# Optimization experiments

Hardware: AMD Instinct MI355X
Metric: run time of the kernel (lower is better)

The kernel has to match this reference:

```python
"""Bidirectional hybrid encoder block: parallel differential-attention and multi-head latent attention branches, each with a SiLU gate path, merged by input-dependent per-channel sigmoid gates and one output projection.

Inputs:
  x          (BATCH, SEQ, D_MODEL) float32 residual stream
  positions  (BATCH, SEQ) int32 token positions (used by ALiBi distances and the decoupled rotary key)
  per-layer parameters stacked along a leading DEPTH axis, plus the final RMSNorm gain.
Output:
  (BATCH, SEQ, D_MODEL)
"""
import math
import jax, jax.numpy as jnp
from jax import lax
import numpy as np

D_MODEL = 2048
BATCH = 4
SEQ = 4096
DEPTH = 1

A_HEADS = 8
A_HEAD_DIM = 64
A_V_DIM = 2 * A_HEAD_DIM
A_WIDTH = A_HEADS * A_V_DIM
B_HEADS = 8
B_Q_LORA = 512
B_KV_LORA = 512
B_NOPE = 128
B_ROPE = 64
B_V_DIM = 128
B_WIDTH = B_HEADS * B_V_DIM
N_BRANCH = 2

ROPE_THETA = 10000.0
NORM_EPS = 1e-6
SUBLN_EPS = 1e-5
Q_BLOCK = 128

A_Q_COLS = A_HEADS * 2 * A_HEAD_DIM
A_K_COLS = A_HEADS * 2 * A_HEAD_DIM
A_V_COLS = A_WIDTH
A_G_COLS = A_WIDTH
B_CQ_COLS = B_Q_LORA
B_CKV_COLS = B_KV_LORA
B_KR_COLS = B_ROPE
B_G_COLS = B_WIDTH
MERGE_COLS = N_BRANCH * D_MODEL
_SIZES = [A_Q_COLS, A_K_COLS, A_V_COLS, A_G_COLS, B_CQ_COLS, B_CKV_COLS, B_KR_COLS, B_G_COLS, MERGE_COLS]
IN_COLS = sum(_SIZES)
SPLIT_POINTS = [int(v) for v in np.cumsum(_SIZES)[:-1]]


def _rmsnorm(x, g, eps=NORM_EPS):
    xf = x.astype(jnp.float32)
    y = xf * lax.rsqrt(jnp.mean(xf * xf, axis=-1, keepdims=True) + eps)
    return y.astype(x.dtype) * g


def _lambda_init(layer_idx):
    return 0.8 - 0.6 * math.exp(-0.3 * layer_idx)


def _alibi_slopes(n_heads):
    return jnp.asarray([2.0 ** (-8.0 * (h + 1) / n_heads) for h in range(n_heads)], dtype=jnp.float32)


def _rope_cos_sin(pos):
    half = B_ROPE // 2
    inv = ROPE_THETA ** (-jnp.arange(half, dtype=jnp.float32) / half)
    ang = pos.astype(jnp.float32)[..., None] * inv
    return jnp.cos(ang), jnp.sin(ang)


def _apply_rope(t, cos, sin):
    half = t.shape[-1] // 2
    t1 = t[..., :half].astype(jnp.float32)
    t2 = t[..., half:].astype(jnp.float32)
    out = jnp.concatenate([t1 * cos - t2 * sin, t1 * sin + t2 * cos], axis=-1)
    return out.astype(t.dtype)


def _to_blocks(t):
    b, s = t.shape[0], t.shape[1]
    nb = s // Q_BLOCK
    return t.reshape(b, nb, Q_BLOCK, *t.shape[2:]).swapaxes(0, 1)


def _from_blocks(t):
    nb, b = t.shape[0], t.shape[1]
    return t.swapaxes(0, 1).reshape(b, nb * Q_BLOCK, *t.shape[3:])


def _diff_attention(q1, q2, k1, k2, v, pos_f, lam, slopes):
    scale = A_HEAD_DIM ** -0.5

    def one_block(args):
        qb1, qb2, pb = args
        dist = jnp.abs(pb[:, :, None] - pos_f[:, None, :])
        bias = -slopes[None, :, None, None] * dist[:, None]
        s1 = jnp.einsum('bqhd,bkhd->bhqk', qb1, k1).astype(jnp.float32) * scale + bias
        s2 = jnp.einsum('bqhd,bkhd->bhqk', qb2, k2).astype(jnp.float32) * scale + bias
        p = jax.nn.softmax(s1, axis=-1) - lam * jax.nn.softmax(s2, axis=-1)
        return jnp.einsum('bhqk,bkhe->bqhe', p.astype(v.dtype), v)

    out = lax.map(one_block, (_to_blocks(q1), _to_blocks(q2), _to_blocks(pos_f)))
    return _from_blocks(out)


def _mla_attention(q_nope, q_rope, k_nope, k_rope, v):
    scale = (B_NOPE + B_ROPE) ** -0.5

    def one_block(args):
        qn, qr = args
        s = (jnp.einsum('bqhd,bkhd->bhqk', qn, k_nope)
             + jnp.einsum('bqhr,bkr->bhqk', qr, k_rope)).astype(jnp.float32) * scale
        p = jax.nn.softmax(s, axis=-1)
        return jnp.einsum('bhqk,bkhe->bqhe', p.astype(v.dtype), v)

    out = lax.map(one_block, (_to_blocks(q_nope), _to_blocks(q_rope)))
    return _from_blocks(out)


def setup_inputs(seed: int = 0) -> dict:
    key = jax.random.key(seed)
    ks = jax.random.split(key, 20)
    f32 = jnp.float32
    nrm = lambda k, shape, fan_in: jax.random.normal(k, shape, f32) * (fan_in ** -0.5)
    gain = lambda k, shape: 1.0 + 0.02 * jax.random.normal(k, shape, f32)
    x = jax.random.normal(ks[0], (BATCH, SEQ, D_MODEL), f32)
    offsets = jax.random.randint(ks[1], (BATCH, 1), 0, 1024, dtype=jnp.int32)
    positions = (jnp.arange(SEQ, dtype=jnp.int32)[None, :] + offsets).astype(jnp.int32)
    return {
        "x": x,
        "positions": positions,
        "norm_g": gain(ks[2], (DEPTH, D_MODEL)),
        "w_in": nrm(ks[3], (DEPTH, D_MODEL, IN_COLS), D_MODEL),
        "lam_q1": 0.1 * jax.random.normal(ks[4], (DEPTH, A_HEAD_DIM), f32),
        "lam_k1": 0.1 * jax.random.normal(ks[5], (DEPTH, A_HEAD_DIM), f32),
        "lam_q2": 0.1 * jax.random.normal(ks[6], (DEPTH, A_HEAD_DIM), f32),
        "lam_k2": 0.1 * jax.random.normal(ks[7], (DEPTH, A_HEAD_DIM), f32),
        "a_subln_g": gain(ks[8], (DEPTH, A_V_DIM)),
        "w_oa": nrm(ks[9], (DEPTH, A_WIDTH, D_MODEL), A_WIDTH),
        "q_norm_g": gain(ks[10], (DEPTH, B_Q_LORA)),
        "w_uq": nrm(ks[11], (DEPTH, B_Q_LORA, B_HEADS * (B_NOPE + B_ROPE)), B_Q_LORA),
        "kv_norm_g": gain(ks[12], (DEPTH, B_KV_LORA)),
        "w_ukv": nrm(ks[13], (DEPTH, B_KV_LORA, B_HEADS * (B_NOPE + B_V_DIM)), B_KV_LORA),
        "w_ob": nrm(ks[14], (DEPTH, B_WIDTH, D_MODEL), B_WIDTH),
        "w_out": nrm(ks[15], (DEPTH, D_MODEL, D_MODEL), D_MODEL),
        "final_g": gain(ks[16], (D_MODEL,)),
    }


def reference(x, positions, norm_g, w_in, lam_q1, lam_k1, lam_q2, lam_k2, a_subln_g, w_oa,
              q_norm_g, w_uq, kv_norm_g, w_ukv, w_ob, w_out, final_g):
    b, s, _ = x.shape
    pos_f = positions.astype(jnp.float32)
    slopes = _alibi_slopes(A_HEADS)
    cos, sin = _rope_cos_sin(positions)
    for layer in range(DEPTH):
        lam_init = _lambda_init(layer)
        h = _rmsnorm(x, norm_g[layer])
        proj = h @ w_in[layer]
        aq, ak, av, ag, cq, ckv, kr, bg, mg = jnp.split(proj, SPLIT_POINTS, axis=-1)

        aq = aq.reshape(b, s, A_HEADS, 2, A_HEAD_DIM)
        ak = ak.reshape(b, s, A_HEADS, 2, A_HEAD_DIM)
        av = av.reshape(b, s, A_HEADS, A_V_DIM)
        lam = (jnp.exp(jnp.sum(lam_q1[layer].astype(jnp.float32) * lam_k1[layer].astype(jnp.float32)))
               - jnp.exp(jnp.sum(lam_q2[layer].astype(jnp.float32) * lam_k2[layer].astype(jnp.float32)))
               + lam_init)
        oa = _diff_attention(aq[..., 0, :], aq[..., 1, :], ak[..., 0, :], ak[..., 1, :], av,
                             pos_f, lam, slopes)
        oa = _rmsnorm(oa, a_subln_g[layer], SUBLN_EPS) * (1.0 - lam_init)
        ya = (oa.reshape(b, s, A_WIDTH) * jax.nn.silu(ag)) @ w_oa[layer]

        q = (_rmsnorm(cq, q_norm_g[layer]) @ w_uq[layer]).reshape(b, s, B_HEADS, B_NOPE + B_ROPE)
        kv = (_rmsnorm(ckv, kv_norm_g[layer]) @ w_ukv[layer]).reshape(b, s, B_HEADS, B_NOPE + B_V_DIM)
        q_nope, q_rope = q[..., :B_NOPE], q[..., B_NOPE:]
        k_nope, vb = kv[..., :B_NOPE], kv[..., B_NOPE:]
        q_rope = _apply_rope(q_rope, cos[:, :, None, :], sin[:, :, None, :])
        k_rope = _apply_rope(kr, cos, sin)
        ob = _mla_attention(q_nope, q_rope, k_nope, k_rope, vb)
        yb = (ob.reshape(b, s, B_WIDTH) * jax.nn.silu(bg)) @ w_ob[layer]

        ga, gb = jnp.split(mg, 2, axis=-1)
        merged = jax.nn.sigmoid(ga) * ya + jax.nn.sigmoid(gb) * yb
        x = x + merged @ w_out[layer]
    return _rmsnorm(x, final_g)
```

## Files before the change

kernel.hip:

```cpp
#include <hip/hip_runtime.h>
#include <cstdio>
#include <cstdint>

#define GAS __attribute__((address_space(1)))
#define LAS __attribute__((address_space(3)))
typedef unsigned short bf16;
typedef short bf16x8 __attribute__((ext_vector_type(8)));
typedef float f32x4 __attribute__((ext_vector_type(4)));
typedef float f32x2 __attribute__((ext_vector_type(2)));
typedef unsigned u32x4 __attribute__((ext_vector_type(4)));
typedef unsigned u32x2 __attribute__((ext_vector_type(2)));

#ifndef MK_N_LAUNCHES
#define MK_N_LAUNCHES 1
#endif
#ifndef REP_P0
#define REP_P0 1
#endif
#ifndef REP_P1
#define REP_P1 1
#endif
#ifndef REP_P2
#define REP_P2 1
#endif
// ... 496 lines not shown
#define PG8_SCHED __builtin_amdgcn_sched_barrier(0)
    Unit cur, nxt; int ui = 0;
    if (!S.next(0, cur)) return;
    f32x4 acc[2][2][4][2];
#pragma unroll
    for (int a = 0; a < 2; ++a)
#pragma unroll
        for (int b = 0; b < 2; ++b)
#pragma unroll
            for (int m = 0; m < 4; ++m)
#pragma unroll
                for (int n = 0; n < 2; ++n) acc[a][b][m][n] = (f32x4){0.f, 0.f, 0.f, 0.f};
    bf16x8 At[4][2], B0[2][2], B1[2][2];
    const char* cA = P.a(cur); const char* cB = P.b(cur);
    PG8_STAGE(PG8_SB(0, 0), cB, voffB); PG8_STAGE(PG8_SB(0, 1), cB + hstep, voffB); PG8_STAGE(PG8_SA(0, 0), cA, voffA); PG8_STAGE(PG8_SA(0, 1), cA + hstep, voffA);
    if (wr == 1) PG8_BAR;
    PG8_WAIT_V(2); PG8_BAR;
    PG8_STAGE(PG8_SB(1, 0), cB + kstep, voffB); PG8_STAGE(PG8_SA(1, 0), cA + kstep, voffA); PG8_STAGE(PG8_SB(1, 1), cB + hstep + kstep, voffB);
    PG8_WAIT_V(6); PG8_BAR;
    for (;;) {
        const bool has_next = S.next(ui + 1, nxt);
        const char* nA = has_next ? P.a(nxt) : cA; const char* nB = has_next ? P.b(nxt) : cB;
        for (int t = 0; t < nt; t += 2) {
            const bool last = (t == nt - 2);
            const char* a1 = cA + (size_t)(t + 1) * kstep;
            const char* a2 = last ? nA : cA + (size_t)(t + 2) * kstep; const char* b2 = last ? nB : cB + (size_t)(t + 2) * kstep;
            const char* a3 = a2 + kstep; const char* b3 = b2 + kstep;
            PG8_LDB(B0, 0, 0); PG8_LDB(B1, 0, 1); PG8_SCHED; PG8_LDA(At, 0, 0); PG8_STAGE(PG8_SA(1, 1), a1 + hstep, voffA);
            PG8_WAIT_V(8); PG8_WAIT_L(0); PG8_BAR; PG8_MMA(0, 0, At, B0); PG8_MMA(0, 1, At, B1); PG8_BAR; PG8_SCHED;
            PG8_LDA(At, 0, 1); PG8_STAGE(PG8_SB(0, 0), b2, voffB); PG8_STAGE(PG8_SB(0, 1), b2 + hstep, voffB); PG8_STAGE(PG8_SA(0, 0), a2, voffA);
            PG8_WAIT_V(8); PG8_WAIT_L(0); PG8_BAR; PG8_MMA(1, 0, At, B0); PG8_MMA(1, 1, At, B1); PG8_BAR; PG8_SCHED;
            PG8_LDB(B0, 1, 0); PG8_LDB(B1, 1, 1); PG8_SCHED; PG8_LDA(At, 1, 0); PG8_STAGE(PG8_SA(0, 1), a2 + hstep, voffA);
            PG8_WAIT_V(8); PG8_WAIT_L(0); PG8_BAR; PG8_MMA(0, 0, At, B0); PG8_MMA(0, 1, At, B1); PG8_BAR; PG8_SCHED;
            PG8_LDA(At, 1, 1); PG8_STAGE(PG8_SB(1, 0), b3, voffB); PG8_STAGE(PG8_SB(1, 1), b3 + hstep, voffB); PG8_STAGE(PG8_SA(1, 0), a3, voffA);
            PG8_WAIT_V(8); PG8_WAIT_L(0); PG8_BAR; PG8_MMA(1, 0, At, B0); PG8_MMA(1, 1, At, B1); PG8_BAR; PG8_SCHED;
        }
        if (wr == 0) PG8_BAR;
        E(acc, cur, wr, wc, fr, fq);
        if (!has_next) break;
        if (!Epi::keep(cur)) {
#pragma unroll
        for (int a = 0; a < 2; ++a)
#pragma unroll
            for (int b = 0; b < 2; ++b)
#pragma unroll
                for (int m = 0; m < 4; ++m)
#pragma unroll
                    for (int n = 0; n < 2; ++n) acc[a][b][m][n] = (f32x4){0.f, 0.f, 0.f, 0.f};
        }
        cur = nxt; cA = nA; cB = nB; ++ui;
        if (wr == 1) PG8_BAR;
    }
    PG8_WAIT_V(0);
    PG8_BAR;
#undef PG8_SA
#undef PG8_SB
#undef PG8_STAGE
#undef PG8_LDA
#undef PG8_LDB
#undef PG8_MMA
#undef PG8_WAIT_V
#undef PG8_WAIT_L
#undef PG8_BAR
#undef PG8_SCHED
}
}

struct SrcPlain { const char* A; const char* B; size_t tstep;
    __device__ __forceinline__ const char* a(const pg8::Unit& u) const { return A + (size_t)u.pm * tstep; }
    __device__ __forceinline__ const char* b(const pg8::Unit& u) const { return B + (size_t)u.pn * tstep; } };
struct SrcP2 { const char *A0, *A1, *B0, *B1; size_t tstep;
    __device__ __forceinline__ const char* a(const pg8::Unit& u) const { return (u.pn < 6 ? A0 : A1) + (size_t)u.pm * tstep; }
    __device__ __forceinline__ const char* b(const pg8::Unit& u) const { return u.pn < 6 ? B0 + (size_t)u.pn * tstep : B1 + (size_t)(u.pn - 6) * tstep; } };

__device__ __forceinline__ float fq_sum(float v) { v += __shfl_xor(v, 16); v += __shfl_xor(v, 32); return v; }
struct EpiP1 {
    static constexpr bool PERM = true; static __device__ __forceinline__ bool keep(const pg8::Unit&) { return false; }
    Frame F;
    __device__ __forceinline__ void operator()(f32x4 (&acc)[2][2][4][2], const pg8::Unit& u, int wr, int wc, int fr, int fq) const {
        const int pn = u.pn, row0 = u.pm * 256 + wr * 64 + fr, c8 = 32 * wc + 8 * fq;
        const float* rstd = W_RSTDX(F);
        if (pn < 16 || (pn >= 20 && pn < 24)) {
            bf16* dst; int cb; bool act = false;
            if (pn < 4) { dst = W_AQ(F); cb = pn * 256; } else if (pn < 8) { dst = W_AK(F); cb = (pn - 4) * 256; } else if (pn < 12) { dst = W_AV(F); cb = (pn - 8) * 256; }
            else if (pn < 16) { dst = W_AGS(F); cb = (pn - 12) * 256; act = true; } else { dst = W_BGS(F); cb = (pn - 20) * 256; act = true; }
#pragma unroll
            for (int ai = 0; ai < 2; ++ai)
#pragma unroll
                for (int m = 0; m < 4; ++m) { const int row = row0 + ai * 128 + m * 16; const float rs = rstd[row]; bf16* rowp = dst + (size_t)row * 1024 + cb + c8;
#pragma unroll
                    for (int bj = 0; bj < 2; ++bj) { f32x4 v0 = acc[ai][bj][m][0] * rs, v1 = acc[ai][bj][m][1] * rs;
                        if (act) {
#pragma unroll
                            for (int e = 0; e < 4; ++e) { v0[e] = silu_f(v0[e]); v1[e] = silu_f(v1[e]); } }
                        *(u32x4*)(rowp + bj * 128) = pg8::pack8(v0, v1); } }
        } else if (pn < 20) {
            bf16* dst = pn < 18 ? W_CQ(F) : W_CKV(F); float* ssq = pn < 18 ? W_SSQQ(F) : W_SSQKV(F); const int cb = (pn & 1) * 256;
#pragma unroll
            for (int ai = 0; ai < 2; ++ai)
#pragma unroll
                for (int m = 0; m < 4; ++m) { const int row = row0 + ai * 128 + m * 16; const float rs = rstd[row]; bf16* rowp = dst + (size_t)row * 512 + cb + c8; float s = 0.f;
#pragma unroll
                    for (int bj = 0; bj < 2; ++bj) { const f32x4 v0 = acc[ai][bj][m][0] * rs, v1 = acc[ai][bj][m][1] * rs;
                        s += (v0[0] * v0[0] + v0[1] * v0[1]) + (v0[2] * v0[2] + v0[3] * v0[3]) + (v1[0] * v1[0] + v1[1] * v1[1]) + (v1[2] * v1[2] + v1[3] * v1[3]);
                        *(u32x4*)(rowp + bj * 128) = pg8::pack8(v0, v1); }
                    s = fq_sum(s);
                    if (fq == 0) ssq[(size_t)row * 8 + (pn & 1) * 4 + wc] = s; }
        } else if (pn < 40) {
            bf16* Rp = W_R(F); bf16* Sp = W_SB(F); const int cb = (pn - 24) * 128 + c8;
#pragma unroll
            for (int ai = 0; ai < 2; ++ai)
#pragma unroll
                for (int m = 0; m < 4; ++m) { const int row = row0 + ai * 128 + m * 16; const float rs = rstd[row]; f32x4 r0, r1, s0, s1;
#pragma unroll
                    for (int e = 0; e < 4; ++e) { const float sa0 = sigm_f(acc[ai][0][m][0][e] * rs), sb0 = sigm_f(acc[ai][1][m][0][e] * rs), sa1 = sigm_f(acc[ai][0][m][1][e] * rs), sb1 = sigm_f(acc[ai][1][m][1][e] * rs);
                        r0[e] = sa0 / sb0; s0[e] = sb0; r1[e] = sa1 / sb1; s1[e] = sb1; }
                    *(u32x4*)(Rp + (size_t)row * 2048 + cb) = pg8::pack8(r0, r1); *(u32x4*)(Sp + (size_t)row * 2048 + cb) = pg8::pack8(s0, s1); }
        }
    }
};
struct EpiKR {
    static constexpr bool PERM = true; static __device__ __forceinline__ bool keep(const pg8::Unit&) { return false; }
    Frame F;
    __device__ __forceinline__ void operator()(f32x4 (&acc)[2][2][4][2], const pg8::Unit& u, int wr, int wc, int fr, int fq) const {
        if (wc != 0) return;
        float* krp = W_KRP(F) + ((size_t)u.part * T + u.pm * 256 + wr * 64 + fr) * 64 + 8 * fq;
#pragma unroll
        for (int ai = 0; ai < 2; ++ai)
#pragma unroll
            for (int m = 0; m < 4; ++m)
#pragma unroll
                for (int bj = 0; bj < 2; ++bj)
#pragma unroll
                    for (int n = 0; n < 2; ++n) *(f32x4*)(krp + (size_t)(ai * 128 + m * 16) * 64 + bj * 32 + 4 * n) = acc[ai][bj][m][n];
    }
};
struct OrderKR { int G, c;
    __device__ bool next(int i, pg8::Unit& u) const { const int L = i * G + c; if (L >= 256) return false; u.pm = L >> 2; u.pn = 40; u.part = L & 3; return true; } };
struct SrcKR { const char* A; const char* B; size_t tstep;
    __device__ __forceinline__ const char* a(const pg8::Unit& u) const { return A + (size_t)u.pm * tstep + (size_t)u.part * 1024; }
    __device__ __forceinline__ const char* b(const pg8::Unit& u) const { return B + (size_t)40 * tstep + (size_t)u.part * 1024; } };
__device__ __forceinline__ void kr_finish(Frame& F) {
    const float* krp = W_KRP(F); const float* rstd = W_RSTDX(F); const f32x2* cs = W_CS(F); bf16* kr = W_KR(F);
    for (int e = (F.vcu * NWAVES + F.wave) * 64 + lane_id(); e < T * 32; e += F.G * NWAVES * 64) {
        const int row = e >> 5, i = e & 31; float x1 = 0.f, x2 = 0.f;
#pragma unroll
        for (int sl = 0; sl < 4; ++sl) { x1 += krp[((size_t)sl * T + row) * 64 + i]; x2 += krp[((size_t)sl * T + row) * 64 + 32 + i]; }
        const float rs = rstd[row]; x1 *= rs; x2 *= rs; const f32x2 c = cs[e];
        kr[(size_t)row * 64 + i] = (bf16)f2bf(x1 * c.x - x2 * c.y); kr[(size_t)row * 64 + 32 + i] = (bf16)f2bf(x1 * c.y + x2 * c.x);
    }
}
struct EpiP2 {
    static constexpr bool PERM = true; static __device__ __forceinline__ bool keep(const pg8::Unit&) { return false; }
    Frame F;
    __device__ __forceinline__ void operator()(f32x4 (&acc)[2][2][4][2], const pg8::Unit& u, int wr, int wc, int fr, int fq) const {
        const int pn = u.pn, row0 = u.pm * 256 + wr * 64 + fr, c8 = 32 * wc + 8 * fq;
        if (pn < 4) {
            bf16* q = W_Q(F); const float* ssq = W_SSQQ(F);
#pragma unroll
            for (int ai = 0; ai < 2; ++ai)
#pragma unroll
                for (int m = 0; m < 4; ++m) { const int row = row0 + ai * 128 + m * 16; const float rs = rstd8(ssq + (size_t)row * 8, 1.f / 512.f, NORM_EPS);
#pragma unroll
                    for (int bj = 0; bj < 2; ++bj) *(u32x4*)(q + (size_t)row * NQ + (2 * pn + bj) * 192 + c8) = pg8::pack8(acc[ai][bj][m][0] * rs, acc[ai][bj][m][1] * rs); }
        } else if (pn < 6) {
            bf16* q = W_Q(F); const float* ssq = W_SSQQ(F); const f32x2* cs = W_CS(F); const int head = 4 * (pn - 4) + wc;
#pragma unroll
            for (int ai = 0; ai < 2; ++ai)
#pragma unroll
                for (int m = 0; m < 4; ++m) { const int row = row0 + ai * 128 + m * 16; const float rs = rstd8(ssq + (size_t)row * 8, 1.f / 512.f, NORM_EPS); const f32x4* cp = (const f32x4*)(cs + (size_t)row * 32 + 8 * fq); f32x4 a0, a1, b0, b1;
#pragma unroll
                    for (int n = 0; n < 2; ++n) { const f32x4 x1 = acc[ai][0][m][n] * rs, x2 = acc[ai][1][m][n] * rs; const f32x4 c01 = cp[2 * n], c23 = cp[2 * n + 1];
// ... 15 lines not shown
};
struct EpiP4 {
    static constexpr bool PERM = true; static __device__ __forceinline__ bool keep(const pg8::Unit& u) { return u.part == 0; }
    Frame F;
    __device__ __forceinline__ void operator()(f32x4 (&acc)[2][2][4][2], const pg8::Unit& u, int wr, int wc, int fr, int fq) const {
        const size_t o0 = (size_t)(u.pm * 256 + wr * 64 + fr) * 2048 + u.pn * 256 + 32 * wc + 8 * fq;
        if (u.part == 0) {
            const bf16* Rp = W_R(F);
#pragma unroll
            for (int ai = 0; ai < 2; ++ai)
#pragma unroll
                for (int m = 0; m < 4; ++m) {
#pragma unroll
                    for (int bj = 0; bj < 2; ++bj) { const u32x4 w = *(const u32x4*)(Rp + o0 + (size_t)(ai * 128 + m * 16) * 2048 + bj * 128); f32x4 r0, r1; pg8::unpack8(w, r0, r1); acc[ai][bj][m][0] *= r0; acc[ai][bj][m][1] *= r1; }
                    if (m & 1) asm volatile("" ::: "memory"); }
        } else {
            const bf16* Sp = W_SB(F); bf16* Mp = W_MERGED(F);
#pragma unroll
            for (int ai = 0; ai < 2; ++ai)
#pragma unroll
                for (int m = 0; m < 4; ++m) {
#pragma unroll
                    for (int bj = 0; bj < 2; ++bj) { const size_t o = o0 + (size_t)(ai * 128 + m * 16) * 2048 + bj * 128; const u32x4 w = *(const u32x4*)(Sp + o); f32x4 s0, s1; pg8::unpack8(w, s0, s1);
                        *(u32x4*)(Mp + o) = pg8::pack8(acc[ai][bj][m][0] * s0, acc[ai][bj][m][1] * s1); }
                    if (m & 1) asm volatile("" ::: "memory"); }
        }
    }
};
struct OrderP4 { pg8::StaticOrder S;
    __device__ bool next(int i, pg8::Unit& u) const { if (!S.next(i >> 1, u)) return false; u.part = i & 1; return true; } };
struct SrcP4 { const char* A; const char* B; size_t tstep;
    __device__ __forceinline__ const char* a(const pg8::Unit& u) const { return A + (size_t)u.pm * tstep + (size_t)u.part * 2048; }
    __device__ __forceinline__ const char* b(const pg8::Unit& u) const { return B + (size_t)u.pn * tstep + (size_t)u.part * 2048; } };
struct EpiP5 {
    static constexpr bool PERM = false; static __device__ __forceinline__ bool keep(const pg8::Unit&) { return false; }
    Frame F;
    __device__ __forceinline__ void operator()(f32x4 (&acc)[2][2][4][2], const pg8::Unit& u, int wr, int wc, int fr, int fq) const {
        const int row0 = u.pm * 256 + wr * 64 + fr, col0 = u.pn * 256 + wc * 32 + 4 * fq; const float* x = IN_X(F); float* out = F.out; float* rowss = W_ROWSS(F);
#pragma unroll
        for (int ai = 0; ai < 2; ++ai)
#pragma unroll
            for (int m = 0; m < 4; ++m) { const int row = row0 + ai * 128 + m * 16; const size_t o = (size_t)row * DM + col0; float s = 0.f;
#pragma unroll
                for (int bj = 0; bj < 2; ++bj)
#pragma unroll
                    for (int n = 0; n < 2; ++n) { const f32x4 y = *(const f32x4*)(x + o + bj * 128 + n * 16) + acc[ai][bj][m][n]; *(f32x4*)(out + o + bj * 128 + n * 16) = y; s += (y[0] * y[0] + y[1] * y[1]) + (y[2] * y[2] + y[3] * y[3]); }
                s = fq_sum(s);
                if (fq == 0) rowss[(size_t)row * 32 + u.pn * 4 + wc] = s; }
    }
};

namespace att {
typedef float f32x16 __attribute__((ext_vector_type(16)));
typedef short s16x4 __attribute__((ext_vector_type(4)));
constexpr int SHM_V = 16384, KBUF = 24576, OFF_K = 2 * SHM_V, OFF_KR = 16384, OFF_WS = OFF_K + 2 * KBUF, OFF_KPOS = OFF_WS + 2048, ATT_LDS = OFF_KPOS + 65536;
constexpr float THR = 8.f;
#define SBAR() __builtin_amdgcn_sched_barrier(0)
__device__ __forceinline__ int crow(int r, int hi) { return (r & 3) + 8 * (r >> 2) + 4 * hi; }
__device__ __forceinline__ unsigned cvtpk(float lo, float hi) { unsigned r; asm volatile("v_cvt_pk_bf16_f32 %0, %1, %2" : "=v"(r) : "v"(lo), "v"(hi)); return r; }
template <int MODE> __device__ __forceinline__ void partialSM(f32x16& p0, f32x16& p1, float& m_reg, float& mn, float& alpha, float qpos, float nslope, const LAS float* kp) {
  constexpr float SCALE = MODE == 0 ? 0.125f : 0.07216878364870322f, C = SCALE * 1.4426950408889634f;
  if (MODE == 0) {
#pragma unroll
    for (int g = 0; g < 4; ++g) { const f32x4 ka = *(const LAS f32x4*)(kp + 8 * g), kb = *(const LAS f32x4*)(kp + 32 + 8 * g);
#pragma unroll
      for (int e = 0; e < 4; ++e) { p0[4 * g + e] = fmaf(nslope, fabsf(qpos - ka[e]), p0[4 * g + e]); p1[4 * g + e] = fmaf(nslope, fabsf(qpos - kb[e]), p1[4 * g + e]); } }
  }
  float pmax = p0[0];
#pragma unroll
  for (int r = 1; r < 16; ++r) pmax = fmaxf(pmax, p0[r]);
#pragma unroll
  for (int r = 0; r < 16; ++r) pmax = fmaxf(pmax, p1[r]);
  { auto rr = __builtin_amdgcn_permlane32_swap(__float_as_uint(pmax), __float_as_uint(pmax), false, false);
    pmax = fmaxf(__uint_as_float(rr[0]), __uint_as_float(rr[1])); }
  if (__builtin_expect(__all(pmax - m_reg <= THR / SCALE), 1)) { mn = m_reg; alpha = 1.f; }
  else { mn = fmaxf(m_reg, pmax); alpha = __builtin_amdgcn_exp2f((m_reg - mn) * C); m_reg = mn; }
  const float mnC = -mn * C;
#pragma unroll
  for (int r = 0; r < 16; ++r) p0[r] = fmaf(p0[r], C, mnC);
#pragma unroll
  for (int r = 0; r < 16; ++r) p1[r] = fmaf(p1[r], C, mnC);
#pragma unroll
  for (int r = 0; r < 16; ++r) p0[r] = __builtin_amdgcn_exp2f(p0[r]);
}
__device__ __forceinline__ void finishSM(f32x16& p0, f32x16& p1, float alpha, float& l_reg, bf16x8& pa0, bf16x8& pa1, bf16x8& pa2, bf16x8& pa3) {
#pragma unroll
  for (int r = 0; r < 16; ++r) p1[r] = __builtin_amdgcn_exp2f(p1[r]);
  float ps = 0;
#pragma unroll
  for (int r = 0; r < 16; ++r) ps += p0[r];
#pragma unroll
  for (int r = 0; r < 16; ++r) ps += p1[r];
  { auto rr = __builtin_amdgcn_permlane32_swap(__float_as_uint(ps), __float_as_uint(ps), false, false);
    ps = __uint_as_float(rr[0]) + __uint_as_float(rr[1]); }
  l_reg = l_reg * alpha + ps;
#define PK4(P, BASE, OUT) do { unsigned a0 = cvtpk(P[BASE + 0], P[BASE + 1]), a1 = cvtpk(P[BASE + 2], P[BASE + 3]);   \
    unsigned b0 = cvtpk(P[BASE + 4], P[BASE + 5]), b1 = cvtpk(P[BASE + 6], P[BASE + 7]);                              \
    auto r0 = __builtin_amdgcn_permlane32_swap(a0, b0, false, false); auto r1 = __builtin_amdgcn_permlane32_swap(a1, b1, false, false); \
    u32x4 w = {r0[0], r1[0], r0[1], r1[1]}; OUT = __builtin_bit_cast(bf16x8, w); } while (0)
  PK4(p0, 0, pa0); PK4(p0, 8, pa1); PK4(p1, 0, pa2); PK4(p1, 8, pa3);
#undef PK4
}
#ifndef ATT_NQL
#define ATT_NQL 4
#endif
constexpr int NQL = ATT_NQL;
constexpr int OFF_QL = OFF_WS + 2048;
#define QFRAG(d) ((d) < 12 - NQL ? qr[(d)] : *(const LAS bf16x8*)(ql + ((d) - (12 - NQL)) * 1024))
template <int MODE> __device__ __forceinline__ void qkt(f32x16& p0, f32x16& p1, const LAS unsigned char* Kb, const bf16x8* qr, const LAS unsigned char* ql, int r32, int hi) {
  p0 = f32x16{}; p1 = f32x16{};
  if (MODE == 0) {
#pragma unroll
    for (int d0 = 0; d0 < 4; ++d0) { const int off = r32 * 128 + (((d0 * 2 + hi) ^ ((r32 >> 1) & 7)) << 4);
      const bf16x8 b0 = *(const LAS bf16x8*)(Kb + off), b1 = *(const LAS bf16x8*)(Kb + off + 4096);
      p0 = __builtin_amdgcn_mfma_f32_32x32x16_bf16(b0, qr[d0], p0, 0, 0, 0); p1 = __builtin_amdgcn_mfma_f32_32x32x16_bf16(b1, qr[d0], p1, 0, 0, 0); }
  } else {
#pragma unroll
    for (int d0 = 0; d0 < 8; ++d0) { const int off = r32 * 256 + (((d0 * 2 + hi) ^ (r32 & 15)) << 4);
      const bf16x8 b0 = *(const LAS bf16x8*)(Kb + off), b1 = *(const LAS bf16x8*)(Kb + off + 8192);
      const bf16x8 qf = QFRAG(d0); p0 = __builtin_amdgcn_mfma_f32_32x32x16_bf16(b0, qf, p0, 0, 0, 0); p1 = __builtin_amdgcn_mfma_f32_32x32x16_bf16(b1, qf, p1, 0, 0, 0); }
#pragma unroll
    for (int d0 = 0; d0 < 4; ++d0) { const int off = OFF_KR + r32 * 128 + (((d0 * 2 + hi) ^ ((r32 >> 1) & 7)) << 4);
      const bf16x8 b0 = *(const LAS bf16x8*)(Kb + off), b1 = *(const LAS bf16x8*)(Kb + off + 4096);
      const bf16x8 qf = QFRAG(8 + d0); p0 = __builtin_amdgcn_mfma_f32_32x32x16_bf16(b0, qf, p0, 0, 0, 0); p1 = __builtin_amdgcn_mfma_f32_32x32x16_bf16(b1, qf, p1, 0, 0, 0); }
  }
}
__device__ __forceinline__ int v_st(int k, int c) { const int kk = (k & ~0xC) | ((k & 4) << 1) | ((k & 8) >> 1); return ((kk >> 3) * 4 + (c >> 5)) * 512 + ((kk & 7) * 32 + (c & 31)) * 2; }
__device__ __forceinline__ int v_rd_base(int lane) { return ((lane & 3) << 3) | (((lane >> 2) & 3) << 6) | (((lane >> 4) & 1) << 5) | (((lane >> 5) & 1) << 8); }
constexpr int v_rd_off(int d0, int ks, int half) { return d0 * 512 + ks * 4096 + half * 2048; }
template <int OFF> __device__ __forceinline__ s16x4 tr_read(int vb) { s16x4 r; asm volatile("ds_read_b64_tr_b16 %0, %1 offset:%2" : "=&v"(r) : "v"(vb), "i"(OFF) : "memory"); return r; }
template <int D0> __device__ __forceinline__ void pv_one(f32x16& od, int vb, bf16x8 pa0, bf16x8 pa1, bf16x8 pa2, bf16x8 pa3) {
  const s16x4 l0 = tr_read<v_rd_off(D0, 0, 0)>(vb), h0 = tr_read<v_rd_off(D0, 0, 1)>(vb), l1 = tr_read<v_rd_off(D0, 1, 0)>(vb), h1 = tr_read<v_rd_off(D0, 1, 1)>(vb);
  const s16x4 l2 = tr_read<v_rd_off(D0, 2, 0)>(vb), h2 = tr_read<v_rd_off(D0, 2, 1)>(vb), l3 = tr_read<v_rd_off(D0, 3, 0)>(vb), h3 = tr_read<v_rd_off(D0, 3, 1)>(vb);
  asm volatile("s_waitcnt lgkmcnt(0)" ::: "memory"); SBAR();
#define PK(L, H) (bf16x8){L[0], L[1], L[2], L[3], H[0], H[1], H[2], H[3]}
  od = __builtin_amdgcn_mfma_f32_32x32x16_bf16(pa0, PK(l0, h0), od, 0, 0, 0);
  od = __builtin_amdgcn_mfma_f32_32x32x16_bf16(pa1, PK(l1, h1), od, 0, 0, 0);
  od = __builtin_amdgcn_mfma_f32_32x32x16_bf16(pa2, PK(l2, h2), od, 0, 0, 0);
  od = __builtin_amdgcn_mfma_f32_32x32x16_bf16(pa3, PK(l3, h3), od, 0, 0, 0);
#undef PK
}
__device__ __forceinline__ void pv_d0(f32x16* o, int vb, bf16x8 pa0, bf16x8 pa1, bf16x8 pa2, bf16x8 pa3) {
  pv_one<0>(o[0], vb, pa0, pa1, pa2, pa3); pv_one<1>(o[1], vb, pa0, pa1, pa2, pa3); pv_one<2>(o[2], vb, pa0, pa1, pa2, pa3); pv_one<3>(o[3], vb, pa0, pa1, pa2, pa3);
}
template <int MODE, int SDEPTH>
__device__ __forceinline__ void attn_core(f32x16 (&o)[4], const bf16* __restrict__ Qw, const bf16* __restrict__ K1, const bf16* __restrict__ K2, const bf16* __restrict__ Vh,
                                          float qpos, float nslope, LAS unsigned char* lds) {
  constexpr int DQ = MODE == 0 ? 4 : 12, LDK1 = MODE == 0 ? 1024 : 2048, LDV = MODE == 0 ? 1024 : 2048, NLD = MODE == 0 ? 3 : 5;
  const int wid = __builtin_amdgcn_readfirstlane((int)threadIdx.x >> 6), lane = lane_id(), tid = wid * 64 + lane, r32 = lane & 31, hi = lane >> 5;
  LAS unsigned char* V_lds = lds; LAS unsigned char* K_lds = lds + OFF_K;
  LAS float* ws = (LAS float*)(lds + OFF_WS) + wid * 64; LAS float* li_l = ws; LAS float* al_l = ws + 32;
  const LAS float* kpl = (const LAS float*)(lds + OFF_KPOS) + 4 * hi;
  constexpr int DQR = MODE == 0 ? 4 : 12 - NQL;
  float m_reg = -1e30f, l_reg = 0; o[0] = f32x16{}; o[1] = f32x16{}; o[2] = f32x16{}; o[3] = f32x16{}; bf16x8 qr[DQR];
#pragma unroll
  for (int d0 = 0; d0 < DQR; ++d0) qr[d0] = *(const bf16x8*)(Qw + d0 * 16);
  const LAS unsigned char* ql = lds + OFF_QL + wid * (NQL * 1024) + lane * 16;
  if (MODE == 1) {
#pragma unroll
    for (int d0 = DQR; d0 < DQ; ++d0) *(LAS bf16x8*)(lds + OFF_QL + wid * (NQL * 1024) + lane * 16 + (d0 - DQR) * 1024) = *(const bf16x8*)(Qw + d0 * 16);
  }
  const int sr = tid >> 4, sc = (tid & 15) * 8, vst0 = v_st(sr, sc), vst1 = v_st(32 + sr, sc);
  const int kn0 = sr * 256 + (((tid & 15) ^ (sr & 15)) << 4), kn1 = kn0 + 32 * 256;
  const int kr_row = tid >> 3, kr_ch = tid & 7, krw = kr_row * 128 + ((kr_ch ^ ((kr_row >> 1) & 7)) << 4);
  const int vb0 = (int)(unsigned)(uintptr_t)V_lds + v_rd_base(lane);
  struct { bf16x8 vs0, vs1, k0, k1, k2; } sr_[SDEPTH];
  const unsigned voV = (unsigned)(sr * LDV + sc) * 2u, voK = MODE == 0 ? (unsigned)(kr_row * LDK1 + kr_ch * 8) * 2u : voV, voR = (unsigned)(kr_row * 64 + kr_ch * 8) * 2u;
  const char* Vb0 = (const char*)Vh; const char* Vb1 = Vb0 + (size_t)32 * LDV * 2; const char* Kb0 = (const char*)K1; const char* Kb1 = Kb0 + (size_t)32 * LDK1 * 2; const char* Rb0 = (const char*)K2;
#define SLOAD(i, kb) do { const size_t tv_ = (size_t)(kb) * LDV * 2, tk_ = (size_t)(kb) * LDK1 * 2; \
    sr_[i].vs0 = *(const bf16x8*)(Vb0 + tv_ + voV); sr_[i].vs1 = *(const bf16x8*)(Vb1 + tv_ + voV); \
    if (MODE == 0) { sr_[i].k0 = *(const bf16x8*)(Kb0 + tk_ + voK); } \
    else { sr_[i].k0 = *(const bf16x8*)(Kb0 + tk_ + voK); sr_[i].k1 = *(const bf16x8*)(Kb1 + tk_ + voK); sr_[i].k2 = *(const bf16x8*)(Rb0 + (size_t)(kb) * 128 + voR); } } while (0)
#define SWRITE(b, i) do { *(LAS bf16x8*)(V_lds + (b) * SHM_V + vst0) = sr_[i].vs0; *(LAS bf16x8*)(V_lds + (b) * SHM_V + vst1) = sr_[i].vs1; \
    if (MODE == 0) { *(LAS bf16x8*)(K_lds + (b) * KBUF + krw) = sr_[i].k0; } \
    else { *(LAS bf16x8*)(K_lds + (b) * KBUF + kn0) = sr_[i].k0; *(LAS bf16x8*)(K_lds + (b) * KBUF + kn1) = sr_[i].k1; *(LAS bf16x8*)(K_lds + (b) * KBUF + OFF_KR + krw) = sr_[i].k2; } } while (0)
#define SWAIT() do { if constexpr (SDEPTH == 2) { if (MODE == 0) asm volatile("s_waitcnt vmcnt(3)" ::: "memory"); else asm volatile("s_waitcnt vmcnt(5)" ::: "memory"); } else asm volatile("s_waitcnt vmcnt(0)" ::: "memory"); } while (0)
#define RESC(a) do { if (__any((a) < 1.f)) { if (hi == 0) al_l[r32] = (a); asm volatile("s_waitcnt lgkmcnt(0)" ::: "memory"); \
    _Pragma("unroll") for (int d = 0; d < 4; ++d) _Pragma("unroll") for (int r = 0; r < 16; ++r) o[d][r] *= al_l[crow(r, hi)]; } } while (0)
  f32x16 pA0, pA1, pB0, pB1; float mnA, mnB, alA, alB; bf16x8 pa0, pa1, pa2, pa3; constexpr int NT = SEQ / 64;
  constexpr int SE = 0, SO = SDEPTH - 1;
  (void)NLD;
  SLOAD(SE, 0); asm volatile("s_waitcnt vmcnt(0)" ::: "memory"); SWRITE(0, SE); __syncthreads();
  qkt<MODE>(pA0, pA1, K_lds, qr, ql, r32, hi); partialSM<MODE>(pA0, pA1, m_reg, mnA, alA, qpos, nslope, kpl);
  SLOAD(SO, 64); if constexpr (SDEPTH == 2) { SLOAD(SE, 2 * 64); }
  SWAIT(); SWRITE(1, SO); __syncthreads();
#pragma unroll 1
  for (int j = 1; j + 1 < NT; j += 2) {
    SBAR(); qkt<MODE>(pB0, pB1, K_lds + KBUF, qr, ql, r32, hi);
    finishSM(pA0, pA1, alA, l_reg, pa0, pa1, pa2, pa3); SBAR();
    SLOAD(SO, (j + SDEPTH) * 64); SBAR();
    pv_d0(o, vb0, pa0, pa1, pa2, pa3); partialSM<MODE>(pB0, pB1, m_reg, mnB, alB, qpos, nslope, kpl + j * 64);
    __syncthreads(); SWAIT(); SWRITE(0, SE);
    RESC(alB); __syncthreads();
    SBAR(); qkt<MODE>(pA0, pA1, K_lds, qr, ql, r32, hi);
    finishSM(pB0, pB1, alB, l_reg, pa0, pa1, pa2, pa3); SBAR();
    if (SDEPTH == 1 || j + 3 < NT) SLOAD(SE, (j + 1 + SDEPTH) * 64); SBAR();
    pv_d0(o, vb0 + SHM_V, pa0, pa1, pa2, pa3); partialSM<MODE>(pA0, pA1, m_reg, mnA, alA, qpos, nslope, kpl + (j + 1) * 64);
    __syncthreads(); SWAIT(); SWRITE(1, SO);
    RESC(alA); __syncthreads();
  }
  SBAR(); qkt<MODE>(pB0, pB1, K_lds + KBUF, qr, ql, r32, hi);
  finishSM(pA0, pA1, alA, l_reg, pa0, pa1, pa2, pa3); SBAR();
  pv_d0(o, vb0, pa0, pa1, pa2, pa3); partialSM<MODE>(pB0, pB1, m_reg, mnB, alB, qpos, nslope, kpl + (NT - 1) * 64);
  __syncthreads(); RESC(alB);
  finishSM(pB0, pB1, alB, l_reg, pa0, pa1, pa2, pa3); SBAR();
  pv_d0(o, vb0 + SHM_V, pa0, pa1, pa2, pa3);
  if (hi == 0) li_l[r32] = l_reg; asm volatile("s_waitcnt lgkmcnt(0)" ::: "memory");
#pragma unroll
  for (int r = 0; r < 16; ++r) { const float rl = __builtin_amdgcn_rcpf(li_l[crow(r, hi)]);
#pragma unroll
    for (int d0 = 0; d0 < 4; ++d0) o[d0][r] *= rl; }
#undef SLOAD
#undef SWRITE
#undef SWAIT
#undef RESC
}
#undef SBAR
}

#ifndef ATT_SDEPTH0
#define ATT_SDEPTH0 2
#endif
#ifndef ATT_SDEPTH1
#define ATT_SDEPTH1 1
#endif
__device__ __forceinline__ void p3_fast(Frame& F) {
    using att::f32x16; using att::crow;
    LAS unsigned char* lds = F.lds;
    const int wid = F.wave;
    const float lam = lambda_full(F);
#ifndef ATT_SKIP_A
    const int nUA = (512 - F.vcu + F.G - 1) / F.G;
#pragma unroll 1
    for (int v = 0; v < 2 * nUA * REP_P3A; ++v) {
        const int u = F.vcu + ((v >> 1) % nUA) * F.G, map = v & 1;
        const int bh = u >> 4, qb = u & 15, b = bh >> 3, h = bh & 7; const size_t tok0 = (size_t)b * SEQ; const int q0 = qb * 256;
        const int lane = lane_id(), tid = wid * 64 + lane, r32 = lane & 31, hi = lane >> 5;
        __syncthreads();
        if (map == 0) { LAS float* kp = (LAS float*)(lds + att::OFF_KPOS); const int* ps = IN_POS(F) + tok0; for (int i = tid; i < SEQ; i += NWAVES * 64) kp[i] = (float)ps[i]; }
        const int qrow = q0 + wid * 32 + r32; const float qpos = (float)IN_POS(F)[tok0 + qrow]; const float nslope = -exp2f(-(float)(h + 1)) * 8.0f;
        const bf16* Qw = W_AQ(F) + (tok0 + qrow) * 1024 + h * 128 + map * 64 + hi * 8;
        const bf16* Kh = W_AK(F) + tok0 * 1024 + h * 128 + map * 64; const bf16* Vh = W_AV(F) + tok0 * 1024 + h * 128;
        f32x16 o[4];
        att::attn_core<0, ATT_SDEPTH0>(o, Qw, Kh, nullptr, Vh, qpos, nslope, lds);
        float* stash = W_STASH(F) + ((size_t)blockIdx.x * 512 + tid) * 64;
        if (map == 0) {
#pragma unroll
            for (int d0 = 0; d0 < 4; ++d0)
#pragma unroll
                for (int g = 0; g < 4; ++g) *(f32x4*)(stash + d0 * 16 + 4 * g) = (f32x4){o[d0][4 * g], o[d0][4 * g + 1], o[d0][4 * g + 2], o[d0][4 * g + 3]};
        } else {
            int rb = q0 + wid * 32 + 4 * hi; asm volatile("" : "+v"(rb));
#pragma unroll
            for (int d0 = 0; d0 < 4; ++d0)
#pragma unroll
                for (int g = 0; g < 4; ++g) { const f32x4 t = *(const f32x4*)(stash + d0 * 16 + 4 * g);
#pragma unroll
                    for (int e = 0; e < 4; ++e) o[d0][4 * g + e] = t[e] - lam * o[d0][4 * g + e]; }
            float ss[16];
#pragma unroll
            for (int r = 0; r < 16; ++r) { float s = 0.f;
#pragma unroll
                for (int d0 = 0; d0 < 4; ++d0) s += o[d0][r] * o[d0][r];
                s += __shfl_xor(s, 1); s += __shfl_xor(s, 2); s += __shfl_xor(s, 4); s += __shfl_xor(s, 8); s += __shfl_xor(s, 16); ss[r] = s; }
            const float* sg = IN_SUBLNG(F); const bf16* ags = W_AGS(F); bf16* abin = W_ABIN(F);
            float gcol[4];
#pragma unroll
            for (int d0 = 0; d0 < 4; ++d0) gcol[d0] = sg[d0 * 32 + r32] * (1.f - LAM_INIT);
#pragma unroll
            for (int r = 0; r < 16; ++r) { const float rs = 1.0f / sqrtf(ss[r] * (1.f / 128.f) + SUBLN_EPS); const size_t row = tok0 + rb + (r & 3) + 8 * (r >> 2);
#pragma unroll
                for (int d0 = 0; d0 < 4; ++d0) { const int col = h * 128 + d0 * 32 + r32; abin[row * 2048 + col] = (bf16)f2bf(o[d0][r] * rs * gcol[d0] * bf2f(ags[row * 1024 + col])); } }
        }
    }
#endif
#ifndef ATT_SKIP_B
#pragma unroll 1
    for (int rep = 0; rep < REP_P3B; ++rep)
#pragma unroll 1
    for (int u = F.vcu; u < 512; u += F.G) {
        const int bh = u >> 4, qb = u & 15, b = bh >> 3, h = bh & 7; const size_t tok0 = (size_t)b * SEQ; const int q0 = qb * 256;
        const int lane = lane_id(), r32 = lane & 31, hi = lane >> 5;
        __syncthreads();
        const int qrow = q0 + wid * 32 + r32;
        const bf16* Qw = W_Q(F) + (tok0 + qrow) * NQ + h * 192 + hi * 8;
        const bf16* Kh = W_KV(F) + tok0 * NKV + h * 256; const bf16* Kr = W_KR(F) + tok0 * 64;
        f32x16 o[4];
        att::attn_core<1, ATT_SDEPTH1>(o, Qw, Kh, Kr, Kh + 128, 0.f, 0.f, lds);
        const bf16* bgs = W_BGS(F); bf16* abin = W_ABIN(F);
        int rb = q0 + wid * 32 + 4 * hi; asm volatile("" : "+v"(rb));
#pragma unroll
        for (int r = 0; r < 16; ++r) { const size_t row = tok0 + rb + (r & 3) + 8 * (r >> 2);
#pragma unroll
            for (int d0 = 0; d0 < 4; ++d0) { const int col = h * 128 + d0 * 32 + r32; abin[row * 2048 + 1024 + col] = (bf16)f2bf(o[d0][r] * bf2f(bgs[row * 1024 + col])); } }
    }
#endif
}

__device__ __forceinline__ void p6_final(Frame& F) {
    const int gw = F.vcu * NWAVES + F.wave, NGW = F.G * NWAVES, lane = lane_id();
    for (int m = gw; m < T; m += NGW) {
        float s = lane < 32 ? W_ROWSS(F)[(size_t)m * 32 + lane] : 0.f;
        s = wave_sum(s);
        const float rs = 1.0f / sqrtf(s * (1.f / DM) + NORM_EPS);
        f32x4* yr = (f32x4*)(F.out + (size_t)m * DM) + lane; const f32x4* gr = (const f32x4*)IN_FINALG(F) + lane;
#pragma unroll
        for (int j = 0; j < 8; ++j) { const f32x4 y = yr[64 * j], g = gr[64 * j]; yr[64 * j] = (f32x4){y.x * rs * g.x, y.y * rs * g.y, y.z * rs * g.z, y.w * rs * g.w}; }
    }
}

__global__ void __launch_bounds__(NWAVES * 64, 2) mk_fwd(Args args) {
    extern __shared__ __attribute__((aligned(16))) unsigned char lds[];
    Frame F;
    F.lds = (LAS unsigned char*)lds;
    F.MISC = (volatile LAS unsigned*)(F.lds + MISC_OFF);
    F.wave = __builtin_amdgcn_readfirstlane((int)threadIdx.x >> 6);
    F.G = gridDim.x; { const int bx = blockIdx.x; F.vcu = (F.G % 8 == 0) ? (bx % 8) * (F.G / 8) + bx / 8 : bx; }
    F.in = args.in; F.out = args.out; F.ws = args.ws;
    for (int u = threadIdx.x; u < (LDS_BYTES - LDSCTL_OFF) / 4; u += NWAVES * 64) ((LAS unsigned*)(F.lds + LDSCTL_OFF))[u] = 0u;
    __syncthreads();
    XcdBarrier bar; bar.bar = W_CTL(F) + CW_BAR + args.li * XCD_BAR_WORDS; bar.x = 0; bar.st = nullptr;
    if (MK_N_LAUNCHES != NPHASE) bar = xcd_barrier_post(W_CTL(F) + CW_BAR + args.li * XCD_BAR_WORDS, F.MISC + 8);
#define GRID_BAR() do { if (MK_N_LAUNCHES != NPHASE) xcd_barrier(bar); } while (0)
    const int lo = args.ph_lo, hi = args.ph_hi;
#define IN(k) (lo <= (k) && (k) < hi)
#define BOTH(k) (IN(k) && IN((k) + 1))
    const int gw = F.vcu * NWAVES + F.wave, NGW = F.G * NWAVES;

    if (IN(0)) { for (int rep = 0; rep < REP_P0; ++rep) p0_prologue(F); if (BOTH(0)) GRID_BAR(); }
    if (IN(1)) {
#if NAIVE_P1
        NEpiP1 e{F}; naive_gemm(W_XB(F), DM, W_WIN(F), DM, T, NP1, DM, e, gw, NGW, lane_id(), 0);
#else
        pg8::StaticOrder S; S.init(T, 40 * 256, F.G, (int)blockIdx.x); SrcPlain P{(const char*)W_XB(F), (const char*)W_WIN(F), (size_t)256 * DM * 2}; EpiP1 E{F};
        for (int rep = 0; rep < REP_P1; ++rep) pg8::gemm_phase(F.lds, DM, DM / 64, S, P, E);
        { OrderKR S2{F.G, F.vcu}; SrcKR P2{(const char*)W_XB(F), (const char*)W_WIN(F), (size_t)256 * DM * 2}; EpiKR E2{F}; pg8::gemm_phase(F.lds, DM, 8, S2, P2, E2); }
#endif
        if (BOTH(1)) GRID_BAR();
    }
    if (IN(2)) {
#if NAIVE_P2
        NEpiQ eq{F}; naive_gemm(W_CQ(F), 512, W_WUQ(F), 512, T, NQ, 512, eq, gw, NGW, lane_id(), 0);
        NEpiKV ek{F}; naive_gemm(W_CKV(F), 512, W_WUKV(F), 512, T, NKV, 512, ek, gw, NGW, lane_id(), 0);
#else
        kr_finish(F);
        pg8::StaticOrder S; S.init(T, NQ + NKV, F.G, (int)blockIdx.x); SrcP2 P{(const char*)W_CQ(F), (const char*)W_CKV(F), (const char*)W_WUQ(F), (const char*)W_WUKV(F), (size_t)256 * 512 * 2}; EpiP2 E{F};
        for (int rep = 0; rep < REP_P2; ++rep) pg8::gemm_phase(F.lds, 512, 8, S, P, E);
#endif
        if (BOTH(2)) GRID_BAR();
    }
    if (IN(3)) {
#if NAIVE_P3
        p3_naive(F);
#else
        p3_fast(F);
#endif
        if (BOTH(3)) GRID_BAR();
    }
    if (IN(4)) {
#if NAIVE_P4
        NEpiMerge e{F}; naive_gemm(W_ABIN(F), 2048, W_WOAB(F), 2048, T, DM, 2048, e, gw, NGW, lane_id(), 1024);
#else
        OrderP4 S; S.S.init(T, DM, F.G, (int)blockIdx.x); SrcP4 P{(const char*)W_ABIN(F), (const char*)W_WOAB(F), (size_t)256 * 2048 * 2}; EpiP4 E{F};
        for (int rep = 0; rep < REP_P4; ++rep) pg8::gemm_phase(F.lds, 2048, 16, S, P, E);
#endif
        if (BOTH(4)) GRID_BAR();
    }
    if (IN(5)) {
#if NAIVE_P5
        NEpiOut e{F}; naive_gemm(W_MERGED(F), 2048, W_WOUT(F), 2048, T, DM, 2048, e, gw, NGW, lane_id(), 0);
#else
// ... 35 lines not shown
```

Before: 2.064 ms.

## Fold softmax scale into Q and reorder diff-attention tiles starting at the query block

The differential-attention branch now bakes the 1/sqrt(d)·log2(e) scale into Q during the projection epilogue, and bakes the ALiBi slope into the stored key and query positions. The QK^T MFMA starts from a -max accumulator instead of applying a separate scale-and-subtract. The KV loop begins at the tile holding the query block (wrapping around), so the running max is near its final value early and rescaling of the output is rarely needed, with a threshold of 8 before a rescale is triggered. This trims per-element FMA and rescale work in the softmax at the cost of extra bf16 rounding of the pre-scaled Q and more complex max handling.

```diff
diff --git a/kernel.hip b/kernel.hip
--- a/kernel.hip
+++ b/kernel.hip
@@ -602,12 +602,13 @@
         const float* rstd = W_RSTDX(F);
         if (pn < 16 || (pn >= 20 && pn < 24)) {
             bf16* dst; int cb; bool act = false;
-            if (pn < 4) { dst = W_AQ(F); cb = pn * 256; } else if (pn < 8) { dst = W_AK(F); cb = (pn - 4) * 256; } else if (pn < 12) { dst = W_AV(F); cb = (pn - 8) * 256; }
+            float osc = 1.f;
+            if (pn < 4) { dst = W_AQ(F); cb = pn * 256; osc = 0.125f * 1.4426950408889634f;   } else if (pn < 8) { dst = W_AK(F); cb = (pn - 4) * 256; } else if (pn < 12) { dst = W_AV(F); cb = (pn - 8) * 256; }
             else if (pn < 16) { dst = W_AGS(F); cb = (pn - 12) * 256; act = true; } else { dst = W_BGS(F); cb = (pn - 20) * 256; act = true; }
 #pragma unroll
             for (int ai = 0; ai < 2; ++ai)
 #pragma unroll
-                for (int m = 0; m < 4; ++m) { const int row = row0 + ai * 128 + m * 16; const float rs = rstd[row]; bf16* rowp = dst + (size_t)row * 1024 + cb + c8;
+                for (int m = 0; m < 4; ++m) { const int row = row0 + ai * 128 + m * 16; const float rs = rstd[row] * osc; bf16* rowp = dst + (size_t)row * 1024 + cb + c8;
 #pragma unroll
                     for (int bj = 0; bj < 2; ++bj) { f32x4 v0 = acc[ai][bj][m][0] * rs, v1 = acc[ai][bj][m][1] * rs;
                         if (act) {
@@ -789,6 +790,39 @@
   for (int r = 0; r < 16; ++r) p1[r] = fmaf(p1[r], C, mnC);
 #pragma unroll
   for (int r = 0; r < 16; ++r) p0[r] = __builtin_amdgcn_exp2f(p0[r]);
+}
+template <bool FIRST> __device__ __forceinline__ void partialSM0(f32x16& p0, f32x16& p1, float& mhat, f32x16& negm, float& l_reg, float& alpha, float qa, const LAS float* kp) {
+  constexpr float THRL = 8.f;
+#pragma unroll
+  for (int g = 0; g < 4; ++g) { const f32x4 ka = *(const LAS f32x4*)(kp + 8 * g), kb = *(const LAS f32x4*)(kp + 32 + 8 * g);
+#pragma unroll
+    for (int e = 0; e < 4; ++e) { p0[4 * g + e] -= fabsf(qa - ka[e]); p1[4 * g + e] -= fabsf(qa - kb[e]); } }
+  float pmax = p0[0];
+#pragma unroll
+  for (int r = 1; r < 16; ++r) pmax = fmaxf(pmax, p0[r]);
+#pragma unroll
+  for (int r = 0; r < 16; ++r) pmax = fmaxf(pmax, p1[r]);
+  { auto rr = __builtin_amdgcn_permlane32_swap(__float_as_uint(pmax), __float_as_uint(pmax), false, false);
+    pmax = fmaxf(__uint_as_float(rr[0]), __uint_as_float(rr[1])); }
+  alpha = 1.f;
+  if (FIRST || __builtin_expect(__any(pmax > THRL), 0)) {
+    const float dl = FIRST ? pmax : fmaxf(pmax, 0.f);
+    mhat += dl;
+#pragma unroll
+    for (int r = 0; r < 16; ++r) { p0[r] -= dl; p1[r] -= dl; }
+#pragma unroll
+    for (int r = 0; r < 16; ++r) negm[r] = -mhat;
+    if (!FIRST) { alpha = __builtin_amdgcn_exp2f(-dl); l_reg *= alpha; }
+  }
+#pragma unroll
+  for (int r = 0; r < 16; ++r) p0[r] = __builtin_amdgcn_exp2f(p0[r]);
+}
+__device__ __forceinline__ void qkt0(f32x16& p0, f32x16& p1, const LAS unsigned char* Kb, const bf16x8* qr, const f32x16& negm, int r32, int hi) {
+#pragma unroll
+  for (int d0 = 0; d0 < 4; ++d0) { const int off = r32 * 128 + (((d0 * 2 + hi) ^ ((r32 >> 1) & 7)) << 4);
+    const bf16x8 b0 = *(const LAS bf16x8*)(Kb + off), b1 = *(const LAS bf16x8*)(Kb + off + 4096);
+    if (d0 == 0) { p0 = __builtin_amdgcn_mfma_f32_32x32x16_bf16(b0, qr[0], negm, 0, 0, 0); p1 = __builtin_amdgcn_mfma_f32_32x32x16_bf16(b1, qr[0], negm, 0, 0, 0); }
+    else { p0 = __builtin_amdgcn_mfma_f32_32x32x16_bf16(b0, qr[d0], p0, 0, 0, 0); p1 = __builtin_amdgcn_mfma_f32_32x32x16_bf16(b1, qr[d0], p1, 0, 0, 0); } }
 }
 __device__ __forceinline__ void finishSM(f32x16& p0, f32x16& p1, float alpha, float& l_reg, bf16x8& pa0, bf16x8& pa1, bf16x8& pa2, bf16x8& pa3) {
 #pragma unroll
@@ -852,7 +886,7 @@
 }
 template <int MODE, int SDEPTH>
 __device__ __forceinline__ void attn_core(f32x16 (&o)[4], const bf16* __restrict__ Qw, const bf16* __restrict__ K1, const bf16* __restrict__ K2, const bf16* __restrict__ Vh,
-                                          float qpos, float nslope, LAS unsigned char* lds) {
+                                          float qpos, float nslope, LAS unsigned char* lds, const int t0  ) {
   constexpr int DQ = MODE == 0 ? 4 : 12, LDK1 = MODE == 0 ? 1024 : 2048, LDV = MODE == 0 ? 1024 : 2048, NLD = MODE == 0 ? 3 : 5;
   const int wid = __builtin_amdgcn_readfirstlane((int)threadIdx.x >> 6), lane = lane_id(), tid = wid * 64 + lane, r32 = lane & 31, hi = lane >> 5;
   LAS unsigned char* V_lds = lds; LAS unsigned char* K_lds = lds + OFF_K;
@@ -886,32 +920,41 @@
     _Pragma("unroll") for (int d = 0; d < 4; ++d) _Pragma("unroll") for (int r = 0; r < 16; ++r) o[d][r] *= al_l[crow(r, hi)]; } } while (0)
   f32x16 pA0, pA1, pB0, pB1; float mnA, mnB, alA, alB; bf16x8 pa0, pa1, pa2, pa3; constexpr int NT = SEQ / 64;
   constexpr int SE = 0, SO = SDEPTH - 1;
-  (void)NLD;
-  SLOAD(SE, 0); asm volatile("s_waitcnt vmcnt(0)" ::: "memory"); SWRITE(0, SE); __syncthreads();
-  qkt<MODE>(pA0, pA1, K_lds, qr, ql, r32, hi); partialSM<MODE>(pA0, pA1, m_reg, mnA, alA, qpos, nslope, kpl);
-  SLOAD(SO, 64); if constexpr (SDEPTH == 2) { SLOAD(SE, 2 * 64); }
+  (void)NLD; (void)mnA; (void)mnB; (void)nslope;
+  f32x16 negm = f32x16{}; float mhat = 0.f;
+#define TI(i) ((t0 + (i)) & (NT - 1))
+#define QKT(P0, P1, KB) do { if constexpr (MODE == 0) qkt0(P0, P1, KB, qr, negm, r32, hi); else qkt<MODE>(P0, P1, KB, qr, ql, r32, hi); } while (0)
+#define PSM(FIRST, P0, P1, MN, AL, i) do { if constexpr (MODE == 0) partialSM0<FIRST>(P0, P1, mhat, negm, l_reg, AL, qpos, kpl + TI(i) * 64); else partialSM<MODE>(P0, P1, m_reg, MN, AL, qpos, nslope, kpl); } while (0)
+#define FSM(P0, P1, AL) do { if constexpr (MODE == 0) finishSM(P0, P1, 1.f, l_reg, pa0, pa1, pa2, pa3); else finishSM(P0, P1, AL, l_reg, pa0, pa1, pa2, pa3); } while (0)
+  SLOAD(SE, TI(0) * 64); asm volatile("s_waitcnt vmcnt(0)" ::: "memory"); SWRITE(0, SE); __syncthreads();
+  QKT(pA0, pA1, K_lds); PSM(true, pA0, pA1, mnA, alA, 0);
+  SLOAD(SO, TI(1) * 64); if constexpr (SDEPTH == 2) { SLOAD(SE, TI(2) * 64); }
   SWAIT(); SWRITE(1, SO); __syncthreads();
 #pragma unroll 1
   for (int j = 1; j + 1 < NT; j += 2) {
-    SBAR(); qkt<MODE>(pB0, pB1, K_lds + KBUF, qr, ql, r32, hi);
-    finishSM(pA0, pA1, alA, l_reg, pa0, pa1, pa2, pa3); SBAR();
-    SLOAD(SO, (j + SDEPTH) * 64); SBAR();
-    pv_d0(o, vb0, pa0, pa1, pa2, pa3); partialSM<MODE>(pB0, pB1, m_reg, mnB, alB, qpos, nslope, kpl + j * 64);
+    SBAR(); QKT(pB0, pB1, K_lds + KBUF);
+    FSM(pA0, pA1, alA); SBAR();
+    SLOAD(SO, TI(j + SDEPTH) * 64); SBAR();
+    pv_d0(o, vb0, pa0, pa1, pa2, pa3); PSM(false, pB0, pB1, mnB, alB, j);
     __syncthreads(); SWAIT(); SWRITE(0, SE);
     RESC(alB); __syncthreads();
-    SBAR(); qkt<MODE>(pA0, pA1, K_lds, qr, ql, r32, hi);
-    finishSM(pB0, pB1, alB, l_reg, pa0, pa1, pa2, pa3); SBAR();
-    if (SDEPTH == 1 || j + 3 < NT) SLOAD(SE, (j + 1 + SDEPTH) * 64); SBAR();
-    pv_d0(o, vb0 + SHM_V, pa0, pa1, pa2, pa3); partialSM<MODE>(pA0, pA1, m_reg, mnA, alA, qpos, nslope, kpl + (j + 1) * 64);
+    SBAR(); QKT(pA0, pA1, K_lds);
+    FSM(pB0, pB1, alB); SBAR();
+    if (SDEPTH == 1 || j + 3 < NT) SLOAD(SE, TI(j + 1 + SDEPTH) * 64); SBAR();
+    pv_d0(o, vb0 + SHM_V, pa0, pa1, pa2, pa3); PSM(false, pA0, pA1, mnA, alA, j + 1);
     __syncthreads(); SWAIT(); SWRITE(1, SO);
     RESC(alA); __syncthreads();
   }
-  SBAR(); qkt<MODE>(pB0, pB1, K_lds + KBUF, qr, ql, r32, hi);
-  finishSM(pA0, pA1, alA, l_reg, pa0, pa1, pa2, pa3); SBAR();
-  pv_d0(o, vb0, pa0, pa1, pa2, pa3); partialSM<MODE>(pB0, pB1, m_reg, mnB, alB, qpos, nslope, kpl + (NT - 1) * 64);
+  SBAR(); QKT(pB0, pB1, K_lds + KBUF);
+  FSM(pA0, pA1, alA); SBAR();
+  pv_d0(o, vb0, pa0, pa1, pa2, pa3); PSM(false, pB0, pB1, mnB, alB, NT - 1);
   __syncthreads(); RESC(alB);
-  finishSM(pB0, pB1, alB, l_reg, pa0, pa1, pa2, pa3); SBAR();
+  FSM(pB0, pB1, alB); SBAR();
   pv_d0(o, vb0 + SHM_V, pa0, pa1, pa2, pa3);
+#undef TI
+#undef QKT
+#undef PSM
+#undef FSM
   if (hi == 0) li_l[r32] = l_reg; asm volatile("s_waitcnt lgkmcnt(0)" ::: "memory");
 #pragma unroll
   for (int r = 0; r < 16; ++r) { const float rl = __builtin_amdgcn_rcpf(li_l[crow(r, hi)]);
@@ -944,12 +987,13 @@
         const int bh = u >> 4, qb = u & 15, b = bh >> 3, h = bh & 7; const size_t tok0 = (size_t)b * SEQ; const int q0 = qb * 256;
         const int lane = lane_id(), tid = wid * 64 + lane, r32 = lane & 31, hi = lane >> 5;
         __syncthreads();
-        if (map == 0) { LAS float* kp = (LAS float*)(lds + att::OFF_KPOS); const int* ps = IN_POS(F) + tok0; for (int i = tid; i < SEQ; i += NWAVES * 64) kp[i] = (float)ps[i]; }
-        const int qrow = q0 + wid * 32 + r32; const float qpos = (float)IN_POS(F)[tok0 + qrow]; const float nslope = -exp2f(-(float)(h + 1)) * 8.0f;
+        const float sl2 = exp2f(-(float)(h + 1)) * 1.4426950408889634f;
+        if (map == 0) { LAS float* kp = (LAS float*)(lds + att::OFF_KPOS); const int* ps = IN_POS(F) + tok0; for (int i = tid; i < SEQ; i += NWAVES * 64) kp[i] = sl2 * (float)ps[i]; }
+        const int qrow = q0 + wid * 32 + r32; const float qpos = sl2 * (float)IN_POS(F)[tok0 + qrow];
         const bf16* Qw = W_AQ(F) + (tok0 + qrow) * 1024 + h * 128 + map * 64 + hi * 8;
         const bf16* Kh = W_AK(F) + tok0 * 1024 + h * 128 + map * 64; const bf16* Vh = W_AV(F) + tok0 * 1024 + h * 128;
         f32x16 o[4];
-        att::attn_core<0, ATT_SDEPTH0>(o, Qw, Kh, nullptr, Vh, qpos, nslope, lds);
+        att::attn_core<0, ATT_SDEPTH0>(o, Qw, Kh, nullptr, Vh, qpos, 0.f, lds, 4 * qb);
         float* stash = W_STASH(F) + ((size_t)blockIdx.x * 512 + tid) * 64;
         if (map == 0) {
 #pragma unroll
@@ -993,7 +1037,7 @@
         const bf16* Qw = W_Q(F) + (tok0 + qrow) * NQ + h * 192 + hi * 8;
         const bf16* Kh = W_KV(F) + tok0 * NKV + h * 256; const bf16* Kr = W_KR(F) + tok0 * 64;
         f32x16 o[4];
-        att::attn_core<1, ATT_SDEPTH1>(o, Qw, Kh, Kr, Kh + 128, 0.f, 0.f, lds);
+        att::attn_core<1, ATT_SDEPTH1>(o, Qw, Kh, Kr, Kh + 128, 0.f, 0.f, lds, 0);
         const bf16* bgs = W_BGS(F); bf16* abin = W_ABIN(F);
         int rb = q0 + wid * 32 + 4 * hi; asm volatile("" : "+v"(rb));
 #pragma unroll
```

Measured after the change: 2.025 ms. No clear change (-1.9%).
